# Kernel optimization log

Measured on AMD Instinct MI355X. Metric: run time of the kernel, lower is better.

Reference implementation:

```python
"""Hybrid bidirectional encoder block (DEPTH layers, post-norm DeepNorm).

Each layer:
  proj = x @ w_in                       one combined input projection, columns split into
                                         [q (8x64) | k (2x64) | v (2x64) | u (512) | v_g (512)]
  attn = windowed GQA (|t-s| <= 128) with ALiBi bias and per-head sink logit, banded 128-blocks
  sgu  = chunked spatial gating: u * (W_s LN(v_g) + b) per 128-position chunk, 8 channel groups
  mix  = concat(RMSNorm(attn), RMSNorm(sgu)) @ w_out
  x    = LN1(alpha * x + mix)
  x    = LN2(alpha * x + relu(x @ w_ff1)^2 @ w_ff2)
Input x: (BATCH, SEQ, D_MODEL) float32. Output: (BATCH, SEQ, D_MODEL).
"""
import jax, jax.numpy as jnp
from jax import lax

D_MODEL = 1024
BATCH = 8
SEQ = 8192
DEPTH = 1

HEAD_DIM = 64
ATTN_WIDTH = D_MODEL // 2
N_Q_HEADS = ATTN_WIDTH // HEAD_DIM
N_KV_HEADS = max(1, N_Q_HEADS // 4)
Q_PER_KV = N_Q_HEADS // N_KV_HEADS
KV_WIDTH = N_KV_HEADS * HEAD_DIM
WINDOW = 128
BLOCK = 128
GMLP_WIDTH = D_MODEL - ATTN_WIDTH
GMLP_GROUPS = GMLP_WIDTH // HEAD_DIM
GMLP_GROUP_DIM = GMLP_WIDTH // GMLP_GROUPS
CHUNK = 128
MIX_WIDTH = ATTN_WIDTH + GMLP_WIDTH
D_FF = 4 * D_MODEL
IN_WIDTH = ATTN_WIDTH + 2 * KV_WIDTH + 2 * GMLP_WIDTH
SPLITS = [ATTN_WIDTH, ATTN_WIDTH + KV_WIDTH, ATTN_WIDTH + 2 * KV_WIDTH,
          ATTN_WIDTH + 2 * KV_WIDTH + GMLP_WIDTH]
ALPHA = (2.0 * DEPTH) ** 0.25
BETA = (8.0 * DEPTH) ** -0.25
LN_EPS = 1e-5
NEG_INF = -1e30


def layer_norm(x, g, b):
    xf = x.astype(jnp.float32)
    mu = jnp.mean(xf, axis=-1, keepdims=True)
    var = jnp.mean(jnp.square(xf - mu), axis=-1, keepdims=True)
    return ((xf - mu) * lax.rsqrt(var + LN_EPS) * g.astype(jnp.float32)
            + b.astype(jnp.float32)).astype(x.dtype)


def rms_norm(x, g):
    xf = x.astype(jnp.float32)
    ms = jnp.mean(jnp.square(xf), axis=-1, keepdims=True)
    return (xf * lax.rsqrt(ms + LN_EPS) * g.astype(jnp.float32)).astype(x.dtype)


def alibi_slopes():
    i = jnp.arange(1, N_Q_HEADS + 1, dtype=jnp.float32)
    return jnp.exp2(-8.0 * i / N_Q_HEADS)


def banded_window_attention(q, k, v, sink):
    B, S = q.shape[0], q.shape[1]
    nb = S // BLOCK
    qb = q.reshape(B, nb, BLOCK, N_KV_HEADS, Q_PER_KV, HEAD_DIM)
    pad = ((0, 0), (BLOCK, BLOCK), (0, 0))
    kp = jnp.pad(k, pad).reshape(B, nb + 2, BLOCK, N_KV_HEADS, HEAD_DIM)
    vp = jnp.pad(v, pad).reshape(B, nb + 2, BLOCK, N_KV_HEADS, HEAD_DIM)
    kb = jnp.concatenate([kp[:, :-2], kp[:, 1:-1], kp[:, 2:]], axis=2)
    vb = jnp.concatenate([vp[:, :-2], vp[:, 1:-1], vp[:, 2:]], axis=2)
    s = jnp.einsum('bnqgrd,bnkgd->bngrqk', qb, kb,
                   preferred_element_type=jnp.float32) * (HEAD_DIM ** -0.5)
    blk = jnp.arange(nb, dtype=jnp.int32)[:, None] * BLOCK
    q_pos = blk + jnp.arange(BLOCK, dtype=jnp.int32)[None, :]
    k_pos = blk - BLOCK + jnp.arange(3 * BLOCK, dtype=jnp.int32)[None, :]
    dist = jnp.abs(q_pos[:, :, None] - k_pos[:, None, :])
    valid = (dist <= WINDOW) & (k_pos[:, None, :] >= 0) & (k_pos[:, None, :] < S)
    slopes = alibi_slopes().reshape(N_KV_HEADS, Q_PER_KV)
    bias = -slopes[None, :, :, None, None] * dist[:, None, None].astype(jnp.float32)
    s = jnp.where(valid[:, None, None], s + bias, NEG_INF)
    sink_b = sink.astype(jnp.float32).reshape(1, 1, N_KV_HEADS, Q_PER_KV, 1, 1)
    m = jnp.maximum(jnp.max(s, axis=-1, keepdims=True), sink_b)
    e = jnp.exp(s - m)
    p = e / (jnp.sum(e, axis=-1, keepdims=True) + jnp.exp(sink_b - m))
    o = jnp.einsum('bngrqk,bnkgd->bnqgrd', p.astype(vb.dtype), vb)
    return o.reshape(B, S, ATTN_WIDTH)


def chunked_spatial_gating(u, vg, ln_g, ln_b, w_s, b_s):
    B, S = u.shape[0], u.shape[1]
    nc = S // CHUNK
    vn = layer_norm(vg, ln_g, ln_b).reshape(B, nc, CHUNK, GMLP_GROUPS, GMLP_GROUP_DIM)
    mixed = jnp.einsum('gts,bnsgc->bntgc', w_s, vn) + b_s.T[None, None, :, :, None]
    return u * mixed.reshape(B, S, GMLP_WIDTH)


def setup_inputs(seed: int = 0) -> dict:
    key = jax.random.key(seed)
    ks = jax.random.split(key, 16)
    f32 = jnp.float32
    L = DEPTH
    x = jax.random.normal(ks[0], (BATCH, SEQ, D_MODEL), f32)
    w_in = jax.random.normal(ks[1], (L, D_MODEL, IN_WIDTH), f32) * D_MODEL ** -0.5
    w_in = w_in.at[:, :, SPLITS[1]:SPLITS[2]].multiply(BETA)
    sink = 0.5 * jax.random.normal(ks[2], (L, N_Q_HEADS), f32)
    gmlp_ln_g = 1.0 + 0.05 * jax.random.normal(ks[3], (L, GMLP_WIDTH), f32)
    gmlp_ln_b = 0.02 * jax.random.normal(ks[4], (L, GMLP_WIDTH), f32)
    w_spatial = jax.random.normal(ks[5], (L, GMLP_GROUPS, CHUNK, CHUNK), f32) * CHUNK ** -0.5
    b_spatial = 1.0 + 0.1 * jax.random.normal(ks[6], (L, GMLP_GROUPS, CHUNK), f32)
    attn_norm_g = 1.0 + 0.05 * jax.random.normal(ks[7], (L, ATTN_WIDTH), f32)
    gmlp_norm_g = 1.0 + 0.05 * jax.random.normal(ks[8], (L, GMLP_WIDTH), f32)
    w_out = jax.random.normal(ks[9], (L, MIX_WIDTH, D_MODEL), f32) * (MIX_WIDTH ** -0.5 * BETA)
    ln1_g = 1.0 + 0.05 * jax.random.normal(ks[10], (L, D_MODEL), f32)
    ln1_b = 0.02 * jax.random.normal(ks[11], (L, D_MODEL), f32)
    w_ff1 = jax.random.normal(ks[12], (L, D_MODEL, D_FF), f32) * (D_MODEL ** -0.5 * BETA)
    w_ff2 = jax.random.normal(ks[13], (L, D_FF, D_MODEL), f32) * (D_FF ** -0.5 * BETA)
    ln2_g = 1.0 + 0.05 * jax.random.normal(ks[14], (L, D_MODEL), f32)
    ln2_b = 0.02 * jax.random.normal(ks[15], (L, D_MODEL), f32)
    return {"x": x, "w_in": w_in, "sink": sink, "gmlp_ln_g": gmlp_ln_g,
            "gmlp_ln_b": gmlp_ln_b, "w_spatial": w_spatial, "b_spatial": b_spatial,
            "attn_norm_g": attn_norm_g, "gmlp_norm_g": gmlp_norm_g, "w_out": w_out,
            "ln1_g": ln1_g, "ln1_b": ln1_b, "w_ff1": w_ff1, "w_ff2": w_ff2,
            "ln2_g": ln2_g, "ln2_b": ln2_b}


def reference(x, w_in, sink, gmlp_ln_g, gmlp_ln_b, w_spatial, b_spatial,
              attn_norm_g, gmlp_norm_g, w_out, ln1_g, ln1_b, w_ff1, w_ff2,
              ln2_g, ln2_b):
    for l in range(DEPTH):
        proj = jnp.einsum('bsd,de->bse', x, w_in[l])
        q, k, v, gu, gv = jnp.split(proj, SPLITS, axis=-1)
        attn = banded_window_attention(q, k, v, sink[l])
        gu = jax.nn.gelu(gu, approximate=False)
        gv = jax.nn.gelu(gv, approximate=False)
        sgu = chunked_spatial_gating(gu, gv, gmlp_ln_g[l], gmlp_ln_b[l],
                                     w_spatial[l], b_spatial[l])
        mixed = jnp.concatenate([rms_norm(attn, attn_norm_g[l]),
                                 rms_norm(sgu, gmlp_norm_g[l])], axis=-1)
        mix_out = jnp.einsum('bse,ed->bsd', mixed, w_out[l])
        x = layer_norm(ALPHA * x + mix_out, ln1_g[l], ln1_b[l])
        h = jnp.square(jax.nn.relu(jnp.einsum('bsd,df->bsf', x, w_ff1[l])))
        ff_out = jnp.einsum('bsf,fd->bsd', h, w_ff2[l])
        x = layer_norm(ALPHA * x + ff_out, ln2_g[l], ln2_b[l])
    return x
```

## Files before the change

kernel.hip:

```cpp
#include <hip/hip_runtime.h>
#include <hip/hip_cooperative_groups.h>
#include <cstdio>
#include <cstdint>
namespace cg = cooperative_groups;
#define MK_N_LAUNCHES 1
namespace pg8 {
#define PG8_LAS __attribute__((address_space(3)))
typedef unsigned short bf16_t;
typedef short bf16x8 __attribute__((ext_vector_type(8)));
typedef float f32x4 __attribute__((ext_vector_type(4)));
typedef unsigned u32x4 __attribute__((ext_vector_type(4)));
constexpr int BM = 256, BK = 64, HALF = 128, HTB = HALF * BK * 2  , STAGE_BYTES = 8 * HTB, NXCD = 8, WGM = 8;

__host__ __device__ __forceinline__ int lds_byte(int r, int c) { const int st = (r >> 4) * 2 + (c >> 5), rr = r & 15, cc = c & 31, ob = rr * 64 + cc * 2; return st * 1024 + (ob ^ (((ob >> 9) & 1) << 5)); }
__host__ __device__ __forceinline__ void stage_rc(int b, int& R, int& C) { const int st = b / 1024, sb = b % 1024, swz = sb ^ (((sb >> 9) & 1) << 5); R = (st >> 1) * 16 + swz / 64; C = (st & 1) * 32 + (swz % 64) / 2; }
__host__ __device__ __forceinline__ int perm32(int rho) { const int n = rho >> 4, i = rho & 15; return 8 * (i >> 2) + 4 * n + (i & 3); }

struct Unit { int pm, pn; };
struct Gemm { const bf16_t* A; const bf16_t* Bt; int M, N, K; };

struct StaticOrder {
    int nM, nN, nwg, G, c;
    __host__ __device__ void init(int M, int N, int G_, int c_) { nM = M / BM; nN = N / BM; nwg = nM * nN; G = G_; c = c_; }
    __host__ __device__ bool next(int i, Unit& u) const {
        const long L = (long)i * G + c; if (L >= nwg) return false;
        int wgid = (int)L; { const int q = nwg / NXCD, r = nwg % NXCD, xcd = wgid % NXCD, off = wgid / NXCD; wgid = (xcd < r ? xcd * (q + 1) : r * (q + 1) + (xcd - r) * q) + off; }
        const int nig = WGM * nN, gid = wgid / nig, fm = gid * WGM, gsz = (nM - fm) < WGM ? (nM - fm) : WGM;
        u.pm = fm + ((wgid % nig) % gsz); u.pn = (wgid % nig) / gsz; return true;
    }
    __device__ __forceinline__ void a_ready(const Unit&) const {}
    __device__ __forceinline__ void done(const Unit&) const {}
};

__device__ __forceinline__ unsigned cvt_pk_bf16(float lo, float hi) { unsigned r; asm volatile("v_cvt_pk_bf16_f32 %0, %1, %2" : "=v"(r) : "v"(lo), "v"(hi)); return r; }
typedef float f32x2 __attribute__((ext_vector_type(2)));
__device__ __forceinline__ f32x2 gelu_pk(f32x2 v) {
    const f32x2 av = __builtin_elementwise_abs(v), d = av * 0.2316418882f + 1.0f;
    f32x2 t; t.x = __builtin_amdgcn_rcpf(d.x); t.y = __builtin_amdgcn_rcpf(d.y);
    f32x2 q = t * 0.5307027145f + (-0.7265760135f); q = q * t + 0.7107068705f; q = q * t + (-0.142248368f); q = q * t + 0.127414796f; q = q * t;
    const f32x2 s = (v * v) * (-0.72134752044f);
    f32x2 e; e.x = __builtin_amdgcn_exp2f(s.x); e.y = __builtin_amdgcn_exp2f(s.y);
    const f32x2 m = v * (q * e), r = v - m;
    f32x2 o; o.x = v.x < 0.f ? m.x : r.x; o.y = v.y < 0.f ? m.y : r.y; return o;
}
typedef unsigned u32x2 __attribute__((ext_vector_type(2)));
typedef __bf16 bf16x2_t __attribute__((ext_vector_type(2)));
__device__ __forceinline__ unsigned cvtpk(float lo, float hi) { f32x2 v = {lo, hi}; bf16x2_t b = __builtin_convertvector(v, bf16x2_t); return __builtin_bit_cast(unsigned, b); }
struct EpiAct {
    static constexpr bool PERM = true, AFTER_DRAIN = false;
    bf16_t* O; int ldc; int mode; float q_scale;
    __device__ __forceinline__ void operator()(const f32x4 (&acc)[2][2][4][2], const Unit& u, int wr, int wc, int fr, int fq) const {
        const int row0 = u.pm * BM + wr * 64 + fr; const int col0 = u.pn * BM + wc * 32 + 8 * fq;
        int act = 2; float sc = 1.f;
        if (mode == 0) { act = (u.pn >= 3) ? 1 : 0; sc = (u.pn < 2) ? q_scale : 1.f; }
#pragma unroll
        for (int ai = 0; ai < 2; ++ai)
#pragma unroll
            for (int m = 0; m < 4; ++m) { bf16_t* rowp = O + (size_t)(row0 + ai * HALF + m * 16) * ldc + col0;
#pragma unroll
                for (int bj = 0; bj < 2; ++bj) { f32x4 v0 = acc[ai][bj][m][0], v1 = acc[ai][bj][m][1];
                    if (act == 1) { f32x2 a = gelu_pk((f32x2){v0[0], v0[1]}), b = gelu_pk((f32x2){v0[2], v0[3]}), c = gelu_pk((f32x2){v1[0], v1[1]}), d = gelu_pk((f32x2){v1[2], v1[3]});
                        v0 = (f32x4){a.x, a.y, b.x, b.y}; v1 = (f32x4){c.x, c.y, d.x, d.y}; }
                    else if (act == 2) {
#pragma unroll
                        for (int k = 0; k < 4; ++k) { const float a = fmaxf(v0[k], 0.f), b = fmaxf(v1[k], 0.f); v0[k] = a * a; v1[k] = b * b; } }
                    else { v0 = v0 * sc; v1 = v1 * sc; }
                    u32x4 w; w.x = cvtpk(v0[0], v0[1]); w.y = cvtpk(v0[2], v0[3]); w.z = cvtpk(v1[0], v1[1]); w.w = cvtpk(v1[2], v1[3]);
                    *(u32x4*)(rowp + bj * HALF) = w; } }
    }
};
struct EpiRes {
    static constexpr bool PERM = false, AFTER_DRAIN = false;
    const float* basef; const bf16_t* baseh; float* out; int ldc; float alpha;
    __device__ __forceinline__ void operator()(const f32x4 (&acc)[2][2][4][2], const Unit& u, int wr, int wc, int fr, int fq) const {
        const int row0 = u.pm * BM + wr * 64 + fr; const int col0 = u.pn * BM + wc * 32 + 4 * fq;
#pragma unroll
        for (int ai = 0; ai < 2; ++ai)
#pragma unroll
            for (int m = 0; m < 4; ++m) { const size_t off = (size_t)(row0 + ai * HALF + m * 16) * ldc + col0;
#pragma unroll
                for (int bj = 0; bj < 2; ++bj)
#pragma unroll
                    for (int n = 0; n < 2; ++n) { const size_t c = off + bj * HALF + n * 16; f32x4 bs;
                        if (basef) bs = *(const f32x4*)(basef + c);
                        else { const u32x2 w = *(const u32x2*)(baseh + c); bs = (f32x4){__uint_as_float(w.x << 16), __uint_as_float(w.x & 0xffff0000u), __uint_as_float(w.y << 16), __uint_as_float(w.y & 0xffff0000u)}; }
                        *(f32x4*)(out + c) = bs * alpha + acc[ai][bj][m][n]; }
                asm volatile("" ::: "memory"); }
    }
};
template <class Epi, class Sched, bool ALIGN_EPI = false, bool SP2 = false>
__device__ __forceinline__ void gemm_phase(PG8_LAS unsigned char* lds, const Gemm g, const Sched& S, const Epi& E) {
    const int tid = threadIdx.x, wid = __builtin_amdgcn_readfirstlane(tid >> 6), lane = tid & 63, wr = wid >> 2, wc = wid & 3, fr = lane & 15, fq = lane >> 4;
    const int K = g.K, nt = K / BK;
    unsigned voffA[2], voffB[2];
#pragma unroll
    for (int i = 0; i < 2; ++i) { int R, C; stage_rc(tid * 16 + i * 8192, R, C); const int Rb = Epi::PERM ? ((R & ~31) + perm32(R & 31)) : R;
        voffA[i] = (unsigned)(R * K + C) * 2u; voffB[i] = (unsigned)(Rb * K + C) * 2u; }
    const size_t kstep = (size_t)(BK * 2);
    const size_t hstep = (size_t)HALF * K * 2;
    const size_t tstep = 2 * hstep;
    const unsigned ldsw = (unsigned)wid * 1024u;
    const int aoff = lds_byte(wr * 64 + fr, fq * 8), boff = lds_byte(wc * 32 + fr, fq * 8);
#define PG8_SA(b, h) (((b) * 2 + (h)) * HTB)
#define PG8_SB(b, h) ((4 + (b) * 2 + (h)) * HTB)
#define PG8_STAGE(bufoff, gbase, voff) do { _Pragma("unroll") for (int _i = 0; _i < 2; ++_i) \
        __builtin_amdgcn_global_load_lds((const unsigned*)((const char*)(gbase) + (voff)[_i]), (PG8_LAS unsigned*)(lds + (bufoff) + ldsw + _i * 8192), 16, 0, 0); } while (0)
#define PG8_LDA(dst, b, h) do { _Pragma("unroll") for (int m = 0; m < 4; ++m) _Pragma("unroll") for (int k = 0; k < 2; ++k) dst[m][k] = *(const PG8_LAS bf16x8*)(lds + PG8_SA(b, h) + aoff + m * 2048 + k * 1024); } while (0)
#define PG8_LDB(dst, b, h) do { _Pragma("unroll") for (int n = 0; n < 2; ++n) _Pragma("unroll") for (int k = 0; k < 2; ++k) dst[n][k] = *(const PG8_LAS bf16x8*)(lds + PG8_SB(b, h) + boff + n * 2048 + k * 1024); } while (0)
#define PG8_MMA(ai, bj, At, Bt) do { __builtin_amdgcn_s_setprio(1); _Pragma("unroll") for (int m = 0; m < 4; ++m) _Pragma("unroll") for (int n = 0; n < 2; ++n) _Pragma("unroll") for (int k = 0; k < 2; ++k) \
        acc[ai][bj][m][n] = __builtin_amdgcn_mfma_f32_16x16x32_bf16(Bt[n][k], At[m][k], acc[ai][bj][m][n], 0, 0, 0); __builtin_amdgcn_s_setprio(0); } while (0)
#define PG8_WAIT_V(n) asm volatile("s_waitcnt vmcnt(" #n ")" ::: "memory")
#define PG8_WAIT_L(n) asm volatile("s_waitcnt lgkmcnt(" #n ")" ::: "memory")
#define PG8_BAR __builtin_amdgcn_s_barrier()
#define PG8_SCHED __builtin_amdgcn_sched_barrier(0)
    Unit cur, nxt; int ui = 0;
    if (!S.next(0, cur)) return;
    f32x4 acc[2][2][4][2];
#pragma unroll
    for (int a = 0; a < 2; ++a)
#pragma unroll
        for (int b = 0; b < 2; ++b)
#pragma unroll
            for (int m = 0; m < 4; ++m)
#pragma unroll
                for (int n = 0; n < 2; ++n) acc[a][b][m][n] = (f32x4){0.f, 0.f, 0.f, 0.f};
    bf16x8 At[4][2], B0[2][2], B1[2][2];
    const char* cA = (const char*)g.A + (size_t)cur.pm * tstep; const char* cB = (const char*)g.Bt + (size_t)cur.pn * tstep;
    S.a_ready(cur);
    if constexpr (SP2) {
        PG8_STAGE(PG8_SB(0, 0), cB, voffB); PG8_STAGE(PG8_SB(0, 1), cB + hstep, voffB); PG8_STAGE(PG8_SA(0, 0), cA, voffA); PG8_STAGE(PG8_SA(0, 1), cA + hstep, voffA);
        if (wr == 1) PG8_BAR;
        PG8_WAIT_V(2); PG8_BAR;
        PG8_STAGE(PG8_SB(1, 0), cB + kstep, voffB); PG8_STAGE(PG8_SA(1, 0), cA + kstep, voffA); PG8_STAGE(PG8_SB(1, 1), cB + hstep + kstep, voffB);
        PG8_WAIT_V(6); PG8_BAR;
    } else {
        PG8_STAGE(PG8_SB(0, 0), cB, voffB); PG8_STAGE(PG8_SA(0, 0), cA, voffA); PG8_STAGE(PG8_SB(0, 1), cB + hstep, voffB); PG8_STAGE(PG8_SA(0, 1), cA + hstep, voffA);
        if (wr == 1) PG8_BAR;
        PG8_WAIT_V(4); PG8_BAR;
        PG8_STAGE(PG8_SB(1, 0), cB + kstep, voffB); PG8_STAGE(PG8_SA(1, 0), cA + kstep, voffA); PG8_STAGE(PG8_SB(1, 1), cB + hstep + kstep, voffB);
        PG8_WAIT_V(6); PG8_BAR;
    }
    for (;;) {
        const bool has_next = S.next(ui + 1, nxt);
        const char* nA = has_next ? (const char*)g.A + (size_t)nxt.pm * tstep : cA; const char* nB = has_next ? (const char*)g.Bt + (size_t)nxt.pn * tstep : cB;
        for (int t = 0; t < nt; t += 2) {
            const bool last = (t == nt - 2);
            const char* a1 = cA + (size_t)(t + 1) * kstep;
            const char* a2 = last ? nA : cA + (size_t)(t + 2) * kstep; const char* b2 = last ? nB : cB + (size_t)(t + 2) * kstep;
            const char* a3 = a2 + kstep; const char* b3 = b2 + kstep;
            if (last && has_next) S.a_ready(nxt);
            if constexpr (SP2) {
            PG8_LDB(B0, 0, 0); PG8_LDB(B1, 0, 1); PG8_SCHED; PG8_LDA(At, 0, 0); PG8_STAGE(PG8_SA(1, 1), a1 + hstep, voffA);
            PG8_WAIT_V(8); PG8_WAIT_L(0); PG8_BAR; PG8_MMA(0, 0, At, B0); PG8_MMA(0, 1, At, B1); PG8_BAR; PG8_SCHED;
            PG8_LDA(At, 0, 1); PG8_STAGE(PG8_SB(0, 0), b2, voffB); PG8_STAGE(PG8_SB(0, 1), b2 + hstep, voffB); PG8_STAGE(PG8_SA(0, 0), a2, voffA);
            PG8_WAIT_V(8); PG8_WAIT_L(0); PG8_BAR; PG8_MMA(1, 0, At, B0); PG8_MMA(1, 1, At, B1); PG8_BAR; PG8_SCHED;
            PG8_LDB(B0, 1, 0); PG8_LDB(B1, 1, 1); PG8_SCHED; PG8_LDA(At, 1, 0); PG8_STAGE(PG8_SA(0, 1), a2 + hstep, voffA);
            PG8_WAIT_V(8); PG8_WAIT_L(0); PG8_BAR; PG8_MMA(0, 0, At, B0); PG8_MMA(0, 1, At, B1); PG8_BAR; PG8_SCHED;
            PG8_LDA(At, 1, 1); PG8_STAGE(PG8_SB(1, 0), b3, voffB); PG8_STAGE(PG8_SB(1, 1), b3 + hstep, voffB); PG8_STAGE(PG8_SA(1, 0), a3, voffA);
            PG8_WAIT_V(8); PG8_WAIT_L(0); PG8_BAR; PG8_MMA(1, 0, At, B0); PG8_MMA(1, 1, At, B1); PG8_BAR; PG8_SCHED;
            } else {
            PG8_LDB(B0, 0, 0); PG8_SCHED; PG8_LDA(At, 0, 0); PG8_STAGE(PG8_SA(1, 1), a1 + hstep, voffA);
            PG8_WAIT_L(8); PG8_BAR; PG8_WAIT_L(0); PG8_MMA(0, 0, At, B0); PG8_BAR; PG8_SCHED;
            PG8_LDB(B1, 0, 1); PG8_STAGE(PG8_SB(0, 0), b2, voffB);
            PG8_BAR; PG8_WAIT_L(0); PG8_MMA(0, 1, At, B1); PG8_BAR;
            PG8_LDA(At, 0, 1); PG8_STAGE(PG8_SA(0, 0), a2, voffA);
            PG8_BAR; PG8_WAIT_L(0); PG8_MMA(1, 0, At, B0); PG8_BAR; PG8_SCHED;
            PG8_STAGE(PG8_SB(0, 1), b2 + hstep, voffB);
            PG8_WAIT_V(6); PG8_BAR; PG8_MMA(1, 1, At, B1); PG8_BAR;
            PG8_LDB(B0, 1, 0); PG8_SCHED; PG8_LDA(At, 1, 0); PG8_STAGE(PG8_SA(0, 1), a2 + hstep, voffA);
            PG8_WAIT_L(8); PG8_BAR; PG8_WAIT_L(0); PG8_MMA(0, 0, At, B0); PG8_BAR; PG8_SCHED;
            PG8_LDB(B1, 1, 1); PG8_STAGE(PG8_SB(1, 0), b3, voffB);
            PG8_BAR; PG8_WAIT_L(0); PG8_MMA(0, 1, At, B1); PG8_BAR;
            PG8_LDA(At, 1, 1); PG8_STAGE(PG8_SA(1, 0), a3, voffA);
            PG8_BAR; PG8_WAIT_L(0); PG8_MMA(1, 0, At, B0); PG8_BAR; PG8_SCHED;
            PG8_STAGE(PG8_SB(1, 1), b3 + hstep, voffB);
            PG8_WAIT_V(6); PG8_BAR; PG8_MMA(1, 1, At, B1); PG8_BAR;
            }
        }
        if constexpr (ALIGN_EPI) { if (wr == 0) PG8_BAR; }
        if constexpr (!Epi::AFTER_DRAIN) { E(acc, cur, wr, wc, fr, fq); S.done(cur); }
        if (!has_next) break;
#pragma unroll
        for (int a = 0; a < 2; ++a)
#pragma unroll
            for (int b = 0; b < 2; ++b)
#pragma unroll
                for (int m = 0; m < 4; ++m)
#pragma unroll
                    for (int n = 0; n < 2; ++n) acc[a][b][m][n] = (f32x4){0.f, 0.f, 0.f, 0.f};
        cur = nxt; cA = nA; cB = nB; ++ui;
        if constexpr (ALIGN_EPI) { if (wr == 1) PG8_BAR; }
    }
    PG8_WAIT_V(0);
    if constexpr (!ALIGN_EPI) { if (wr == 0) PG8_BAR; }
    PG8_BAR;
    if constexpr (Epi::AFTER_DRAIN) { E.fused(acc, cur, wr, wc, fr, fq, lds, wid, lane); S.done(cur); }
#undef PG8_SA
#undef PG8_SB
#undef PG8_STAGE
#undef PG8_LDA
#undef PG8_LDB
#undef PG8_MMA
#undef PG8_WAIT_V
#undef PG8_WAIT_L
#undef PG8_BAR
#undef PG8_SCHED
}
}

constexpr int BATCH = 8, SEQ = 8192, DM = 1024, MROWS = BATCH * SEQ, NIN = 1792, FF = 4096;
constexpr int COL_K = 512, COL_V = 640, COL_U = 768, COL_VG = 1280;
constexpr float ALPHA = 1.18920711500272f;
constexpr float LN_EPS = 1e-5f, LOG2E = 1.4426950408889634f, QSCALE = 0.125f * LOG2E;
constexpr int NWAVES = 8, NTHREADS = NWAVES * 64;
constexpr int LDS_BYTES = 147456;
#ifndef MK_N_LAUNCHES
#define MK_N_LAUNCHES 1
#endif
constexpr int N_PHASES = 8;

constexpr size_t MiB = 1u << 20;
constexpr size_t WS_WIN = 2 * MiB, WS_WOUT = 6 * MiB, WS_WF1 = 8 * MiB, WS_WF2 = 16 * MiB, WS_WSP = 24 * MiB;
constexpr size_t WS_X1 = 32 * MiB;
constexpr size_t WS_XB = 160 * MiB;
constexpr size_t WS_PROJ = 288 * MiB;
constexpr size_t WS_MIX = 512 * MiB;
constexpr size_t WS_H = 512 * MiB;
constexpr size_t WS_END = 1024 * MiB;

typedef unsigned short bf16_t;
typedef short bf16x8 __attribute__((ext_vector_type(8)));
typedef short s16x4 __attribute__((ext_vector_type(4)));
typedef float f32x4 __attribute__((ext_vector_type(4)));
typedef float f32x16 __attribute__((ext_vector_type(16)));
typedef unsigned u32x4 __attribute__((ext_vector_type(4)));
typedef unsigned u32x2 __attribute__((ext_vector_type(2)));
#define LAS __attribute__((address_space(3)))
using pg8::cvtpk;
__device__ __forceinline__ float bflo(unsigned w) { return __uint_as_float(w << 16); }
__device__ __forceinline__ float bfhi(unsigned w) { return __uint_as_float(w & 0xffff0000u); }
__device__ __forceinline__ float wave_sum(float v) {
#pragma unroll
    for (int o = 1; o < 64; o <<= 1) v += __shfl_xor(v, o);
    return v;
}

__device__ __forceinline__ void p0_transpose_item(const float* W, int K, int N, bf16_t* WT, LAS float* scr, int item, int lane) {
    const int nblk = N / 32, kb = item / nblk, nb = item % nblk, k0 = 64 * kb, n0 = 32 * nb;
#pragma unroll 8
    for (int i = 0; i < 32; ++i) { const int kk = 2 * i + (lane >> 5); scr[kk * 33 + (lane & 31)] = W[(size_t)(k0 + kk) * N + n0 + (lane & 31)]; }
    asm volatile("s_waitcnt lgkmcnt(0)" ::: "memory");
    const int c = lane & 7;
#pragma unroll
    for (int j = 0; j < 4; ++j) { const int n = (lane >> 3) + 8 * j; const LAS float* s = scr + (8 * c) * 33 + n;
        u32x4 o; o.x = cvtpk(s[0 * 33], s[1 * 33]); o.y = cvtpk(s[2 * 33], s[3 * 33]); o.z = cvtpk(s[4 * 33], s[5 * 33]); o.w = cvtpk(s[6 * 33], s[7 * 33]);
        *(u32x4*)(WT + (size_t)(n0 + n) * K + k0 + 8 * c) = o; }
    asm volatile("s_waitcnt lgkmcnt(0)" ::: "memory");
}
__device__ __forceinline__ void row_to_bf16(const float* xrow, bf16_t* orow, int lane) {
    const f32x4* xr = (const f32x4*)xrow + lane; u32x2* o8 = (u32x2*)orow + lane;
    f32x4 v[4];
#pragma unroll
    for (int j = 0; j < 4; ++j) v[j] = xr[64 * j];
#pragma unroll
    for (int j = 0; j < 4; ++j) { u32x2 w; w.x = cvtpk(v[j].x, v[j].y); w.y = cvtpk(v[j].z, v[j].w); o8[64 * j] = w; }
}
__device__ __forceinline__ void ln_row(const float* xrow, const f32x4 (&g)[4], const f32x4 (&b)[4], bf16_t* oh, float* of, int lane) {
    const f32x4* xr = (const f32x4*)xrow + lane;
    f32x4 v[4]; float s = 0.f;
#pragma unroll
    for (int j = 0; j < 4; ++j) { v[j] = xr[64 * j]; s += (v[j].x + v[j].y) + (v[j].z + v[j].w); }
    const float mean = wave_sum(s) * (1.f / DM); float s2 = 0.f;
#pragma unroll
    for (int j = 0; j < 4; ++j) { v[j] = v[j] - mean; s2 += (v[j].x * v[j].x + v[j].y * v[j].y) + (v[j].z * v[j].z + v[j].w * v[j].w); }
    const float rstd = 1.f / sqrtf(wave_sum(s2) * (1.f / DM) + LN_EPS);
#pragma unroll
    for (int j = 0; j < 4; ++j) { const f32x4 o = v[j] * rstd * g[j] + b[j];
        if (oh) { u32x2 w; w.x = cvtpk(o.x, o.y); w.y = cvtpk(o.z, o.w); ((u32x2*)oh + lane)[64 * j] = w; }
        else ((f32x4*)of + lane)[64 * j] = o; }
}

namespace mix {
constexpr int KS = 144, VS = 192;
constexpr int OFF_K = 0, OFF_V = 384 * KS;
constexpr int VNS = 1088;
constexpr int OFF_SSQA = 128 * VNS;
constexpr int OFF_SSQ8 = OFF_SSQA + 1024;
static_assert(OFF_V + 384 * VS <= OFF_SSQA && OFF_SSQ8 + 4096 <= LDS_BYTES, "P2 LDS map");

__device__ __forceinline__ bf16x8 tr_frag(const LAS unsigned char* p0, const LAS unsigned char* p1) {
    const s16x4 lo = __builtin_bit_cast(s16x4, __builtin_amdgcn_ds_read_tr16_b64_v4i16((LAS s16x4*)p0));
    const s16x4 hi = __builtin_bit_cast(s16x4, __builtin_amdgcn_ds_read_tr16_b64_v4i16((LAS s16x4*)p1));
    return (bf16x8){lo[0], lo[1], lo[2], lo[3], hi[0], hi[1], hi[2], hi[3]};
}
#define MFMA32(a, b, c) __builtin_amdgcn_mfma_f32_32x32x16_bf16((a), (b), (c), 0, 0, 0)

__device__ __forceinline__ void kv_fetch(u32x4 (&pk)[6], u32x4 (&pv)[6], const bf16_t* __restrict__ proj, int b, int n, int g, int tid) {
#pragma unroll
    for (int i = 0; i < 6; ++i) { const int c = tid + NTHREADS * i, j = c >> 3, ch = c & 7, kpos = n * 128 - 128 + j;
        pk[i] = (u32x4){0u, 0u, 0u, 0u}; pv[i] = (u32x4){0u, 0u, 0u, 0u};
        if (kpos >= 0 && kpos < SEQ) { const bf16_t* src = proj + ((size_t)b * SEQ + kpos) * NIN + COL_K + g * 64 + ch * 8; pk[i] = *(const u32x4*)src; pv[i] = *(const u32x4*)(src + (COL_V - COL_K)); } }
}
__device__ __forceinline__ void kv_commit(LAS unsigned char* lds, const u32x4 (&pk)[6], const u32x4 (&pv)[6], int tid) {
#pragma unroll
    for (int i = 0; i < 6; ++i) { const int c = tid + NTHREADS * i, j = c >> 3, ch = c & 7;
        *(LAS u32x4*)(lds + OFF_K + j * KS + ch * 16) = pk[i]; *(LAS u32x4*)(lds + OFF_V + j * VS + ch * 16) = pv[i]; }
}
__device__ __forceinline__ void attn_unit(LAS unsigned char* lds, const bf16_t* __restrict__ proj, bf16_t* __restrict__ mixed, const float* __restrict__ sink, const float* __restrict__ ga, int b, int n) {
    int tid = threadIdx.x; asm volatile("" : "+v"(tid));
    const int lane = tid & 63, r32 = lane & 31, h = lane >> 5, wid = __builtin_amdgcn_readfirstlane(tid >> 6), qs = wid & 3, hp = wid >> 2;
    const size_t row0 = (size_t)b * SEQ + (size_t)n * 128;
    const int qrel = 32 * qs + r32;
    const bf16_t* qrow = proj + (row0 + qrel) * NIN;
    const int grp = lane >> 4, i16 = lane & 15, qq = i16 >> 2, pp = i16 & 3;
    const int vlane = (4 * h + qq) * VS + (16 * (grp & 1) + 4 * pp) * 2;
    const int klane = r32 * KS + h * 16;
    unsigned held[4][16]; float ssq = 0.f;
    u32x4 pk[6], pv[6];
    kv_fetch(pk, pv, proj, b, n, 0, tid);
    const int kt_lo = (n == 0) ? ((4 - qs) > 0 ? 4 - qs : 0) : 0;
    const int kt_hi = (n == SEQ / 128 - 1) ? ((8 - qs) < 9 ? 8 - qs : 9) : 9;
#pragma unroll
    for (int g = 0; g < 2; ++g) {
        bf16x8 qr[4];
#pragma unroll
        for (int d0 = 0; d0 < 4; ++d0) qr[d0] = *(const bf16x8*)(qrow + (4 * g + 2 * hp) * 64 + d0 * 16 + h * 8);
        __syncthreads();
        kv_commit(lds, pk, pv, tid);
        if (g == 0) kv_fetch(pk, pv, proj, b, n, 1, tid);
        __syncthreads();
#pragma unroll
        for (int hh = 0; hh < 2; ++hh) {
            const int head = 4 * g + 2 * hp + hh;
            if (hh == 1) {
#pragma unroll
                for (int d0 = 0; d0 < 4; ++d0) qr[d0] = *(const bf16x8*)(qrow + head * 64 + d0 * 16 + h * 8); }
            float m = sink[head] * LOG2E, l = (h == 0) ? 1.f : 0.f;
            f32x16 o0 = {}, o1 = {};
// ... 95 lines not shown
            const f32x16& a = (e >> 1) ? a1 : a0; const int rq = 2 * (e & 1);
            const float v0 = bflo(x0) * (a[4 * rq + 0] + bs), v1 = bfhi(x0) * (a[4 * rq + 1] + bs), v2 = bflo(x1) * (a[4 * rq + 2] + bs), v3 = bfhi(x1) * (a[4 * rq + 3] + bs);
            const float v4 = bflo(y0) * (a[4 * rq + 4] + bs), v5 = bfhi(y0) * (a[4 * rq + 5] + bs), v6 = bflo(y1) * (a[4 * rq + 6] + bs), v7 = bfhi(y1) * (a[4 * rq + 7] + bs);
            ss += ((v0 * v0 + v1 * v1) + (v2 * v2 + v3 * v3)) + ((v4 * v4 + v5 * v5) + (v6 * v6 + v7 * v7));
            hv[tb][4 * e + 0] = cvtpk(v0, v1); hv[tb][4 * e + 1] = cvtpk(v2, v3); hv[tb][4 * e + 2] = cvtpk(v4, v5); hv[tb][4 * e + 3] = cvtpk(v6, v7); }
        ss += __shfl_xor(ss, 32); if (h == 0) ssq8[g * 128 + t] = ss;
        if (tb < 3) {
#pragma unroll
            for (int ks = 0; ks < 8; ++ks) wf[ks] = wn[ks]; }
    }
    __syncthreads();
#pragma unroll
    for (int tb = 0; tb < 4; ++tb) {
        const int t = 32 * tb + r32;
        float tot = 0.f;
#pragma unroll
        for (int gg = 0; gg < 8; ++gg) tot += ssq8[gg * 128 + t];
        const float rstd = 1.f / sqrtf(tot * (1.f / 512.f) + LN_EPS);
        bf16_t* orow = mixed + (row0 + t) * DM + 512 + 64 * g + 8 * h;
#pragma unroll
        for (int e = 0; e < 4; ++e) { const int db = e >> 1, rq = 2 * (e & 1);
            const f32x4 ge = *(const f32x4*)(gn + 64 * g + 32 * db + 8 * rq + 4 * h), go = *(const f32x4*)(gn + 64 * g + 32 * db + 8 * rq + 8 + 4 * h);
            const unsigned w0 = hv[tb][4 * e + 0], w1 = hv[tb][4 * e + 1], w2 = hv[tb][4 * e + 2], w3 = hv[tb][4 * e + 3];
            unsigned x0 = cvtpk(bflo(w0) * rstd * ge.x, bfhi(w0) * rstd * ge.y), x1 = cvtpk(bflo(w1) * rstd * ge.z, bfhi(w1) * rstd * ge.w);
            unsigned y0 = cvtpk(bflo(w2) * rstd * go.x, bfhi(w2) * rstd * go.y), y1 = cvtpk(bflo(w3) * rstd * go.z, bfhi(w3) * rstd * go.w);
            swap32(x0, y0); swap32(x1, y1);
            *(u32x4*)(orow + 16 * e) = (u32x4){x0, x1, y0, y1}; }
    }
}
__device__ __forceinline__ void sgu_unit(LAS unsigned char* lds, const bf16_t* __restrict__ proj, bf16_t* __restrict__ mixed, const float* __restrict__ lng, const float* __restrict__ lnb,
                                         const bf16_t* __restrict__ wsb, const float* __restrict__ bsp, const float* __restrict__ gn, int b, int n) {
    int tid = threadIdx.x; asm volatile("" : "+v"(tid));
    const int lane = tid & 63, wid = __builtin_amdgcn_readfirstlane(tid >> 6);
    const size_t row0 = (size_t)b * SEQ + (size_t)n * 128;
    const f32x4 ga = *(const f32x4*)(lng + lane * 8), gb = *(const f32x4*)(lng + lane * 8 + 4), ba = *(const f32x4*)(lnb + lane * 8), bb = *(const f32x4*)(lnb + lane * 8 + 4);
    u32x4 vw[8];
#pragma unroll
    for (int i = 0; i < 8; ++i) vw[i] = *(const u32x4*)(proj + (row0 + wid * 16 + i) * NIN + COL_VG + lane * 8);
    __syncthreads();
#pragma unroll
    for (int hb = 0; hb < 2; ++hb) {
        u32x4 vc[8];
#pragma unroll
        for (int i = 0; i < 8; ++i) vc[i] = vw[i];
        if (hb == 0) {
#pragma unroll
            for (int i = 0; i < 8; ++i) vw[i] = *(const u32x4*)(proj + (row0 + wid * 16 + 8 + i) * NIN + COL_VG + lane * 8); }
#pragma unroll
        for (int i = 0; i < 8; ++i) { const int t = wid * 16 + hb * 8 + i; const u32x4 w = vc[i];
            float v[8] = {bflo(w.x), bfhi(w.x), bflo(w.y), bfhi(w.y), bflo(w.z), bfhi(w.z), bflo(w.w), bfhi(w.w)};
            float s = 0.f;
#pragma unroll
            for (int k = 0; k < 8; ++k) s += v[k];
            const float mean = wave_sum(s) * (1.f / 512.f); float s2 = 0.f;
#pragma unroll
            for (int k = 0; k < 8; ++k) { v[k] -= mean; s2 += v[k] * v[k]; }
            const float rstd = 1.f / sqrtf(wave_sum(s2) * (1.f / 512.f) + LN_EPS);
            u32x4 o; o.x = cvtpk(v[0] * rstd * ga.x + ba.x, v[1] * rstd * ga.y + ba.y); o.y = cvtpk(v[2] * rstd * ga.z + ba.z, v[3] * rstd * ga.w + ba.w);
            o.z = cvtpk(v[4] * rstd * gb.x + bb.x, v[5] * rstd * gb.y + bb.y); o.w = cvtpk(v[6] * rstd * gb.z + bb.z, v[7] * rstd * gb.w + bb.w);
            *(LAS u32x4*)(lds + t * VNS + lane * 16) = o; }
    }
    __syncthreads();
    sgu_compute(lds, proj, mixed, wsb, bsp, gn, row0);
}
}

struct Args { const float* in[16]; float* out; unsigned char* ws; int ph_lo, ph_hi; };
__global__ void __launch_bounds__(NTHREADS, 2) fwd_kernel(Args args) {
    extern __shared__ __attribute__((aligned(16))) unsigned char lds_raw[];
    LAS unsigned char* lds = (LAS unsigned char*)lds_raw;
    cg::grid_group grid = cg::this_grid();
    int tid = threadIdx.x; asm volatile("" : "+v"(tid));
    const int lane = tid & 63, wave = __builtin_amdgcn_readfirstlane(tid >> 6);
    const int G = gridDim.x, bx = blockIdx.x;
    const int vcu = (G % 8 == 0) ? (bx % 8) * (G / 8) + bx / 8 : bx;
    const int gw = vcu * NWAVES + wave, NGW = G * NWAVES;
    unsigned char* ws = args.ws;
    const float* x = args.in[0]; const float* w_in = args.in[1]; const float* sink = args.in[2]; const float* lng = args.in[3]; const float* lnb = args.in[4];
    const float* w_sp = args.in[5]; const float* b_sp = args.in[6]; const float* ga = args.in[7]; const float* gn = args.in[8]; const float* w_out = args.in[9];
    const float* ln1g = args.in[10]; const float* ln1b = args.in[11]; const float* w_f1 = args.in[12]; const float* w_f2 = args.in[13]; const float* ln2g = args.in[14]; const float* ln2b = args.in[15];
    bf16_t* WIN = (bf16_t*)(ws + WS_WIN); bf16_t* WOUT = (bf16_t*)(ws + WS_WOUT); bf16_t* WF1 = (bf16_t*)(ws + WS_WF1); bf16_t* WF2 = (bf16_t*)(ws + WS_WF2); bf16_t* WSP = (bf16_t*)(ws + WS_WSP);
    bf16_t* X1 = (bf16_t*)(ws + WS_X1); bf16_t* XB = (bf16_t*)(ws + WS_XB); bf16_t* PROJ = (bf16_t*)(ws + WS_PROJ); bf16_t* MIX = (bf16_t*)(ws + WS_MIX); bf16_t* HB = (bf16_t*)(ws + WS_H);
    float* out = args.out;
    const int lo = args.ph_lo, hi = args.ph_hi;
#define IN(k) (lo <= (k) && (k) < hi)
#define SEAM(k) do { if (IN(k) && IN((k) + 1)) grid.sync(); } while (0)
#ifndef PROBE_PHASE
#define PROBE_PHASE -1
#endif
#define REPS(k) for (int rep_ = 0; rep_ < ((k) == PROBE_PHASE ? 2 : 1); ++rep_, ((k) == PROBE_PHASE && rep_ == 1 ? grid.sync() : (void)0))

    REPS(0) if (IN(0)) {
        LAS float* scr = (LAS float*)(lds + wave * 16384);
        constexpr int I_IN = (DM / 64) * (NIN / 32), I_OUT = (DM / 64) * (DM / 32), I_F1 = (DM / 64) * (FF / 32), I_F2 = (FF / 64) * (DM / 32), I_SP = 8 * 128 * 128 / 512;
        constexpr int NITEMS = I_IN + I_OUT + I_F1 + I_F2 + I_SP;
        for (int it = gw; it < NITEMS; it += NGW) {
            int r = it;
            if (r < I_IN) { p0_transpose_item(w_in, DM, NIN, WIN, scr, r, lane); continue; } r -= I_IN;
            if (r < I_OUT) { p0_transpose_item(w_out, DM, DM, WOUT, scr, r, lane); continue; } r -= I_OUT;
            if (r < I_F1) { p0_transpose_item(w_f1, DM, FF, WF1, scr, r, lane); continue; } r -= I_F1;
            if (r < I_F2) { p0_transpose_item(w_f2, FF, DM, WF2, scr, r, lane); continue; } r -= I_F2;
            { const int sg = r >> 5, stb = (r >> 3) & 3, sks = r & 7;
              const float* src = w_sp + ((size_t)(sg * 128 + 32 * stb + (lane & 31))) * 128 + 16 * sks + 8 * (lane >> 5); const f32x4 a = *(const f32x4*)src, b = *(const f32x4*)(src + 4);
              u32x4 o; o.x = cvtpk(a.x, a.y); o.y = cvtpk(a.z, a.w); o.z = cvtpk(b.x, b.y); o.w = cvtpk(b.z, b.w); *(u32x4*)(WSP + (size_t)r * 512 + lane * 8) = o; }
        }
        for (int m = gw; m < MROWS; m += NGW) row_to_bf16(x + (size_t)m * DM, XB + (size_t)m * DM, lane);
    }
    SEAM(0);
    REPS(1) if (IN(1)) {
        pg8::Gemm g{XB, WIN, MROWS, NIN, DM}; pg8::StaticOrder S; S.init(MROWS, NIN, G, bx);
        pg8::EpiAct E{PROJ, NIN, 0, QSCALE};
        pg8::gemm_phase<pg8::EpiAct, pg8::StaticOrder, true, true>(lds, g, S, E);
    }
    SEAM(1);
    REPS(2) if (IN(2)) {
        constexpr int NU = BATCH * (SEQ / 128);
        const int per = (NU + G - 1) / G;
        for (int i = 0; i < per; ++i) { const int u = vcu * per + i; if (u >= NU) break;
            const int b = u / (SEQ / 128), n = u % (SEQ / 128);
#ifndef PROBE_P2
#define PROBE_P2 0
#endif
            for (int rp = 0; rp < (PROBE_P2 == 1 ? 2 : 1); ++rp) mix::attn_unit(lds, PROJ, MIX, sink, ga, b, n);
            for (int rp = 0; rp < (PROBE_P2 == 2 ? 2 : 1); ++rp) mix::sgu_unit(lds, PROJ, MIX, lng, lnb, WSP, b_sp, gn, b, n); }
    }
    SEAM(2);
    REPS(3) if (IN(3)) {
        pg8::Gemm g{MIX, WOUT, MROWS, DM, DM}; pg8::StaticOrder S; S.init(MROWS, DM, G, bx);
        pg8::EpiRes E{x, nullptr, out, DM, ALPHA};
        pg8::gemm_phase<pg8::EpiRes, pg8::StaticOrder, true, true>(lds, g, S, E);
    }
    SEAM(3);
    REPS(4) if (IN(4)) {
        f32x4 g4[4], b4[4];
#pragma unroll
        for (int j = 0; j < 4; ++j) { g4[j] = ((const f32x4*)ln1g + lane)[64 * j]; b4[j] = ((const f32x4*)ln1b + lane)[64 * j]; }
        for (int m = gw; m < MROWS; m += NGW) ln_row(out + (size_t)m * DM, g4, b4, X1 + (size_t)m * DM, nullptr, lane);
    }
    SEAM(4);
    REPS(5) if (IN(5)) {
        pg8::Gemm g{X1, WF1, MROWS, FF, DM}; pg8::StaticOrder S; S.init(MROWS, FF, G, bx);
        pg8::EpiAct E{HB, FF, 1, 1.f};
        pg8::gemm_phase<pg8::EpiAct, pg8::StaticOrder, true, true>(lds, g, S, E);
    }
    SEAM(5);
    REPS(6) if (IN(6)) {
        pg8::Gemm g{HB, WF2, MROWS, DM, FF}; pg8::StaticOrder S; S.init(MROWS, DM, G, bx);
        pg8::EpiRes E{nullptr, X1, out, DM, ALPHA};
        pg8::gemm_phase<pg8::EpiRes, pg8::StaticOrder, true, true>(lds, g, S, E);
    }
    SEAM(6);
    REPS(7) if (IN(7)) {
        f32x4 g4[4], b4[4];
#pragma unroll
        for (int j = 0; j < 4; ++j) { g4[j] = ((const f32x4*)ln2g + lane)[64 * j]; b4[j] = ((const f32x4*)ln2b + lane)[64 * j]; }
        for (int m = gw; m < MROWS; m += NGW) ln_row(out + (size_t)m * DM, g4, b4, nullptr, out + (size_t)m * DM, lane);
    }
#undef IN
#undef SEAM
}

extern "C" void kernel_launch(void* const* d_in, const int* in_sizes, int n_in, void* d_out, int out_size, void* d_ws, size_t ws_size, hipStream_t stream) {
    static int grid = 0;
    if (grid == 0) {
        if (n_in != 16 || in_sizes[0] != MROWS * DM || out_size != MROWS * DM || ws_size < WS_END) {
            fprintf(stderr, "kernel_launch: unexpected shapes (n_in %d, in0 %d, out %d, ws %zu); nothing launched\n", n_in, n_in > 0 ? in_sizes[0] : -1, out_size, ws_size); grid = -1; return; }
        int dev = 0, cus = 0, per_cu = 0;
        if (hipGetDevice(&dev) != hipSuccess || hipDeviceGetAttribute(&cus, hipDeviceAttributeMultiprocessorCount, dev) != hipSuccess) { grid = -1; return; }
        if (hipFuncSetAttribute((const void*)fwd_kernel, hipFuncAttributeMaxDynamicSharedMemorySize, LDS_BYTES) != hipSuccess) { fprintf(stderr, "kernel_launch: hipFuncSetAttribute failed\n"); grid = -1; return; }
        if (hipOccupancyMaxActiveBlocksPerMultiprocessor(&per_cu, (const void*)fwd_kernel, NTHREADS, LDS_BYTES) != hipSuccess || per_cu < 1) { fprintf(stderr, "kernel_launch: occupancy query says %d blocks per CU\n", per_cu); per_cu = 1; }
        (void)hipGetLastError();
        grid = cus * per_cu;
    }
    if (grid < 0) return;
    Args a{};
    for (int i = 0; i < 16; ++i) a.in[i] = (const float*)d_in[i];
    a.out = (float*)d_out; a.ws = (unsigned char*)d_ws;
    if (MK_N_LAUNCHES == 1) {
        a.ph_lo = 0; a.ph_hi = N_PHASES;
        void* kargs[] = {&a};
        const hipError_t e = hipLaunchCooperativeKernel((const void*)fwd_kernel, dim3(grid), dim3(NTHREADS), kargs, LDS_BYTES, stream);
        if (e != hipSuccess) fprintf(stderr, "kernel_launch: cooperative launch failed: %s (grid %d)\n", hipGetErrorString(e), grid);
    } else {
        for (int k = 0; k < N_PHASES; ++k) { a.ph_lo = k; a.ph_hi = k + 1;
            hipLaunchKernelGGL(fwd_kernel, dim3(grid), dim3(NTHREADS), LDS_BYTES, stream, a); }
    }
}
```

Baseline: 1.935 ms.

## Fold LN1 into out-proj epilogue stats and FF1 weights, removing LN phase

The out-projection GEMM epilogue now writes the un-normalized residual as bf16 and accumulates per-row partial sum and sum-of-squares in LDS, so the separate LN1 row pass is removed. LN1's gamma is folded into the transposed FF1 weights, and the column sums of gamma·W and beta·W are precomputed. The FF-up epilogue applies the mean and rstd correction before relu², and the FF-down epilogue rebuilds the normalized residual from the stored stats. This saves a full read and write of the fp32 activation and one grid sync. In exchange it feeds un-normalized bf16 values to the GEMM and computes variance as E[x²]-mean², which may cost accuracy.

```diff
diff --git a/kernel.hip b/kernel.hip
--- a/kernel.hip
+++ b/kernel.hip
@@ -85,6 +85,84 @@
                         if (basef) bs = *(const f32x4*)(basef + c);
                         else { const u32x2 w = *(const u32x2*)(baseh + c); bs = (f32x4){__uint_as_float(w.x << 16), __uint_as_float(w.x & 0xffff0000u), __uint_as_float(w.y << 16), __uint_as_float(w.y & 0xffff0000u)}; }
                         *(f32x4*)(out + c) = bs * alpha + acc[ai][bj][m][n]; }
+                asm volatile("" ::: "memory"); }
+    }
+};
+struct EpiLnStat {
+    static constexpr bool PERM = false, AFTER_DRAIN = false;
+    const float* basef; bf16_t* V; float* stats; int ldc; float alpha; PG8_LAS unsigned char* xl;
+    __device__ __forceinline__ void operator()(const f32x4 (&acc)[2][2][4][2], const Unit& u, int wr, int wc, int fr, int fq) const {
+        PG8_LAS f32x2* P = (PG8_LAS f32x2*)xl;
+        const int row0 = u.pm * BM + wr * 64 + fr; const int col0 = u.pn * BM + wc * 32 + 4 * fq;
+#pragma unroll
+        for (int ai = 0; ai < 2; ++ai)
+#pragma unroll
+            for (int m = 0; m < 4; ++m) { const size_t off = (size_t)(row0 + ai * HALF + m * 16) * ldc + col0; float s = 0.f, q = 0.f;
+#pragma unroll
+                for (int bj = 0; bj < 2; ++bj)
+#pragma unroll
+                    for (int n = 0; n < 2; ++n) { const size_t c = off + bj * HALF + n * 16; const f32x4 bs = *(const f32x4*)(basef + c); const f32x4 v = bs * alpha + acc[ai][bj][m][n];
+                        s += (v[0] + v[1]) + (v[2] + v[3]); q += (v[0] * v[0] + v[1] * v[1]) + (v[2] * v[2] + v[3] * v[3]);
+                        u32x2 w; w.x = cvtpk(v[0], v[1]); w.y = cvtpk(v[2], v[3]); *(u32x2*)(V + c) = w; }
+                s += __shfl_xor(s, 16); s += __shfl_xor(s, 32); q += __shfl_xor(q, 16); q += __shfl_xor(q, 32);
+                if (fq == 0) P[(ai * HALF + wr * 64 + m * 16 + fr) * 4 + wc] = (f32x2){s, q};
+                asm volatile("" ::: "memory"); }
+        asm volatile("s_waitcnt lgkmcnt(0)" ::: "memory"); __builtin_amdgcn_s_barrier(); asm volatile("" ::: "memory");
+        const int tid = threadIdx.x;
+        if (tid < BM) { const f32x2 a = P[tid * 4 + 0], b = P[tid * 4 + 1], c = P[tid * 4 + 2], d = P[tid * 4 + 3];
+            *(f32x2*)(stats + ((size_t)(u.pm * BM + tid) * 4 + u.pn) * 2) = (f32x2){(a.x + b.x) + (c.x + d.x), (a.y + b.y) + (c.y + d.y)}; }
+    }
+};
+__device__ __forceinline__ void row_stats(const float* stats, int row, float eps, float& rstd, float& rm) {
+    const f32x4 s0 = *(const f32x4*)(stats + (size_t)row * 8), s1 = *(const f32x4*)(stats + (size_t)row * 8 + 4);
+    const float S = (s0[0] + s0[2]) + (s1[0] + s1[2]), Q = (s0[1] + s0[3]) + (s1[1] + s1[3]);
+    const float mean = S * (1.f / 1024.f), var = fmaxf(Q * (1.f / 1024.f) - mean * mean, 0.f);
+    rstd = 1.f / sqrtf(var + eps); rm = rstd * mean;
+}
+struct EpiFfUp {
+    static constexpr bool PERM = true, AFTER_DRAIN = false;
+    bf16_t* O; int ldc; const float* stats; const float* cg; const float* cb; float eps;
+    __device__ __forceinline__ void operator()(const f32x4 (&acc)[2][2][4][2], const Unit& u, int wr, int wc, int fr, int fq) const {
+        const int row0 = u.pm * BM + wr * 64 + fr; const int col0 = u.pn * BM + wc * 32 + 8 * fq;
+        f32x4 cgv[2][2], cbv[2][2];
+#pragma unroll
+        for (int bj = 0; bj < 2; ++bj)
+#pragma unroll
+            for (int n = 0; n < 2; ++n) { cgv[bj][n] = *(const f32x4*)(cg + col0 + bj * HALF + 4 * n); cbv[bj][n] = *(const f32x4*)(cb + col0 + bj * HALF + 4 * n); }
+#pragma unroll
+        for (int ai = 0; ai < 2; ++ai)
+#pragma unroll
+            for (int m = 0; m < 4; ++m) { const int row = row0 + ai * HALF + m * 16; float rstd, rm; row_stats(stats, row, eps, rstd, rm);
+                bf16_t* rowp = O + (size_t)row * ldc + col0;
+#pragma unroll
+                for (int bj = 0; bj < 2; ++bj) { f32x4 v0 = acc[ai][bj][m][0] * rstd + (cbv[bj][0] - cgv[bj][0] * rm), v1 = acc[ai][bj][m][1] * rstd + (cbv[bj][1] - cgv[bj][1] * rm);
+#pragma unroll
+                    for (int k = 0; k < 4; ++k) { const float a = fmaxf(v0[k], 0.f), b = fmaxf(v1[k], 0.f); v0[k] = a * a; v1[k] = b * b; }
+                    u32x4 w; w.x = cvtpk(v0[0], v0[1]); w.y = cvtpk(v0[2], v0[3]); w.z = cvtpk(v1[0], v1[1]); w.w = cvtpk(v1[2], v1[3]);
+                    *(u32x4*)(rowp + bj * HALF) = w; } }
+    }
+};
+struct EpiFfDown {
+    static constexpr bool PERM = false, AFTER_DRAIN = false;
+    const bf16_t* V; const float* stats; const float* g; const float* b; float* out; int ldc; float alpha, eps;
+    __device__ __forceinline__ void operator()(const f32x4 (&acc)[2][2][4][2], const Unit& u, int wr, int wc, int fr, int fq) const {
+        const int row0 = u.pm * BM + wr * 64 + fr; const int col0 = u.pn * BM + wc * 32 + 4 * fq;
+        f32x4 gv[2][2], bv[2][2];
+#pragma unroll
+        for (int bj = 0; bj < 2; ++bj)
+#pragma unroll
+            for (int n = 0; n < 2; ++n) { gv[bj][n] = *(const f32x4*)(g + col0 + bj * HALF + n * 16) * alpha; bv[bj][n] = *(const f32x4*)(b + col0 + bj * HALF + n * 16) * alpha; }
+#pragma unroll
+        for (int ai = 0; ai < 2; ++ai)
+#pragma unroll
+            for (int m = 0; m < 4; ++m) { const int row = row0 + ai * HALF + m * 16; float rstd, rm; row_stats(stats, row, eps, rstd, rm);
+                const size_t off = (size_t)row * ldc + col0;
+#pragma unroll
+                for (int bj = 0; bj < 2; ++bj)
+#pragma unroll
+                    for (int n = 0; n < 2; ++n) { const size_t c = off + bj * HALF + n * 16; const u32x2 w = *(const u32x2*)(V + c);
+                        const f32x4 vv = (f32x4){__uint_as_float(w.x << 16), __uint_as_float(w.x & 0xffff0000u), __uint_as_float(w.y << 16), __uint_as_float(w.y & 0xffff0000u)};
+                        *(f32x4*)(out + c) = (vv * rstd - rm) * gv[bj][n] + bv[bj][n] + acc[ai][bj][m][n]; }
                 asm volatile("" ::: "memory"); }
     }
 };
@@ -217,10 +295,13 @@
 #ifndef MK_N_LAUNCHES
 #define MK_N_LAUNCHES 1
 #endif
-constexpr int N_PHASES = 8;
+constexpr int N_PHASES = 7;
 
 constexpr size_t MiB = 1u << 20;
 constexpr size_t WS_WIN = 2 * MiB, WS_WOUT = 6 * MiB, WS_WF1 = 8 * MiB, WS_WF2 = 16 * MiB, WS_WSP = 24 * MiB;
+constexpr size_t WS_STAT1 = 26 * MiB;
+constexpr size_t WS_CGP = 28 * MiB, WS_CBP = WS_CGP + 256 * 1024;
+constexpr size_t WS_CG = 29 * MiB, WS_CB = WS_CG + 16 * 1024;
 constexpr size_t WS_X1 = 32 * MiB;
 constexpr size_t WS_XB = 160 * MiB;
 constexpr size_t WS_PROJ = 288 * MiB;
@@ -254,6 +335,25 @@
 #pragma unroll
     for (int j = 0; j < 4; ++j) { const int n = (lane >> 3) + 8 * j; const LAS float* s = scr + (8 * c) * 33 + n;
         u32x4 o; o.x = cvtpk(s[0 * 33], s[1 * 33]); o.y = cvtpk(s[2 * 33], s[3 * 33]); o.z = cvtpk(s[4 * 33], s[5 * 33]); o.w = cvtpk(s[6 * 33], s[7 * 33]);
+        *(u32x4*)(WT + (size_t)(n0 + n) * K + k0 + 8 * c) = o; }
+    asm volatile("s_waitcnt lgkmcnt(0)" ::: "memory");
+}
+__device__ __forceinline__ void p0_transpose_ff1(const float* W, const float* g, const float* b, bf16_t* WT, float* cgp, float* cbp, LAS float* scr, int item, int lane) {
+    constexpr int K = DM, N = FF;
+    const int nblk = N / 32, kb = item / nblk, nb = item % nblk, k0 = 64 * kb, n0 = 32 * nb;
+#pragma unroll 8
+    for (int i = 0; i < 32; ++i) { const int kk = 2 * i + (lane >> 5); scr[kk * 33 + (lane & 31)] = W[(size_t)(k0 + kk) * N + n0 + (lane & 31)]; }
+    asm volatile("s_waitcnt lgkmcnt(0)" ::: "memory");
+    { const int n = lane & 31, hf = lane >> 5; float sg = 0.f, sb = 0.f;
+#pragma unroll 8
+      for (int kk = 0; kk < 32; ++kk) { const int k = hf * 32 + kk; const float w = scr[k * 33 + n]; sg += g[k0 + k] * w; sb += b[k0 + k] * w; }
+      sg += __shfl_xor(sg, 32); sb += __shfl_xor(sb, 32);
+      if (hf == 0) { cgp[(size_t)kb * N + n0 + n] = sg; cbp[(size_t)kb * N + n0 + n] = sb; } }
+    const int c = lane & 7;
+    const f32x4 ga = *(const f32x4*)(g + k0 + 8 * c), gb = *(const f32x4*)(g + k0 + 8 * c + 4);
+#pragma unroll
+    for (int j = 0; j < 4; ++j) { const int n = (lane >> 3) + 8 * j; const LAS float* s = scr + (8 * c) * 33 + n;
+        u32x4 o; o.x = cvtpk(s[0 * 33] * ga.x, s[1 * 33] * ga.y); o.y = cvtpk(s[2 * 33] * ga.z, s[3 * 33] * ga.w); o.z = cvtpk(s[4 * 33] * gb.x, s[5 * 33] * gb.y); o.w = cvtpk(s[6 * 33] * gb.z, s[7 * 33] * gb.w);
         *(u32x4*)(WT + (size_t)(n0 + n) * K + k0 + 8 * c) = o; }
     asm volatile("s_waitcnt lgkmcnt(0)" ::: "memory");
 }
@@ -515,6 +615,7 @@
     bf16_t* WIN = (bf16_t*)(ws + WS_WIN); bf16_t* WOUT = (bf16_t*)(ws + WS_WOUT); bf16_t* WF1 = (bf16_t*)(ws + WS_WF1); bf16_t* WF2 = (bf16_t*)(ws + WS_WF2); bf16_t* WSP = (bf16_t*)(ws + WS_WSP);
     bf16_t* X1 = (bf16_t*)(ws + WS_X1); bf16_t* XB = (bf16_t*)(ws + WS_XB); bf16_t* PROJ = (bf16_t*)(ws + WS_PROJ); bf16_t* MIX = (bf16_t*)(ws + WS_MIX); bf16_t* HB = (bf16_t*)(ws + WS_H);
     float* out = args.out;
+    float* STAT1 = (float*)(ws + WS_STAT1); float* CGP = (float*)(ws + WS_CGP); float* CBP = (float*)(ws + WS_CBP); float* CG = (float*)(ws + WS_CG); float* CB = (float*)(ws + WS_CB);
     const int lo = args.ph_lo, hi = args.ph_hi;
 #define IN(k) (lo <= (k) && (k) < hi)
 #define SEAM(k) do { if (IN(k) && IN((k) + 1)) grid.sync(); } while (0)
@@ -531,7 +632,7 @@
             int r = it;
             if (r < I_IN) { p0_transpose_item(w_in, DM, NIN, WIN, scr, r, lane); continue; } r -= I_IN;
             if (r < I_OUT) { p0_transpose_item(w_out, DM, DM, WOUT, scr, r, lane); continue; } r -= I_OUT;
-            if (r < I_F1) { p0_transpose_item(w_f1, DM, FF, WF1, scr, r, lane); continue; } r -= I_F1;
+            if (r < I_F1) { p0_transpose_ff1(w_f1, ln1g, ln1b, WF1, CGP, CBP, scr, r, lane); continue; } r -= I_F1;
             if (r < I_F2) { p0_transpose_item(w_f2, FF, DM, WF2, scr, r, lane); continue; } r -= I_F2;
             { const int sg = r >> 5, stb = (r >> 3) & 3, sks = r & 7;
               const float* src = w_sp + ((size_t)(sg * 128 + 32 * stb + (lane & 31))) * 128 + 16 * sks + 8 * (lane >> 5); const f32x4 a = *(const f32x4*)src, b = *(const f32x4*)(src + 4);
@@ -541,6 +642,10 @@
     }
     SEAM(0);
     REPS(1) if (IN(1)) {
+        for (int n = gw * 64 + lane; n < 2 * FF; n += NGW * 64) { const int which = n / FF, nn = n % FF; const float* src = which ? CBP : CGP; float acc = 0.f;
+#pragma unroll
+            for (int kb = 0; kb < 16; ++kb) acc += src[(size_t)kb * FF + nn];
+            (which ? CB : CG)[nn] = acc; }
         pg8::Gemm g{XB, WIN, MROWS, NIN, DM}; pg8::StaticOrder S; S.init(MROWS, NIN, G, bx);
         pg8::EpiAct E{PROJ, NIN, 0, QSCALE};
         pg8::gemm_phase<pg8::EpiAct, pg8::StaticOrder, true, true>(lds, g, S, E);
@@ -560,30 +665,23 @@
     SEAM(2);
     REPS(3) if (IN(3)) {
         pg8::Gemm g{MIX, WOUT, MROWS, DM, DM}; pg8::StaticOrder S; S.init(MROWS, DM, G, bx);
-        pg8::EpiRes E{x, nullptr, out, DM, ALPHA};
-        pg8::gemm_phase<pg8::EpiRes, pg8::StaticOrder, true, true>(lds, g, S, E);
+        pg8::EpiLnStat E{x, X1, STAT1, DM, ALPHA, lds + 131072};
+        pg8::gemm_phase<pg8::EpiLnStat, pg8::StaticOrder, true, true>(lds, g, S, E);
     }
     SEAM(3);
     REPS(4) if (IN(4)) {
-        f32x4 g4[4], b4[4];
-#pragma unroll
-        for (int j = 0; j < 4; ++j) { g4[j] = ((const f32x4*)ln1g + lane)[64 * j]; b4[j] = ((const f32x4*)ln1b + lane)[64 * j]; }
-        for (int m = gw; m < MROWS; m += NGW) ln_row(out + (size_t)m * DM, g4, b4, X1 + (size_t)m * DM, nullptr, lane);
+        pg8::Gemm g{X1, WF1, MROWS, FF, DM}; pg8::StaticOrder S; S.init(MROWS, FF, G, bx);
+        pg8::EpiFfUp E{HB, FF, STAT1, CG, CB, LN_EPS};
+        pg8::gemm_phase<pg8::EpiFfUp, pg8::StaticOrder, true, true>(lds, g, S, E);
     }
     SEAM(4);
     REPS(5) if (IN(5)) {
-        pg8::Gemm g{X1, WF1, MROWS, FF, DM}; pg8::StaticOrder S; S.init(MROWS, FF, G, bx);
-        pg8::EpiAct E{HB, FF, 1, 1.f};
-        pg8::gemm_phase<pg8::EpiAct, pg8::StaticOrder, true, true>(lds, g, S, E);
+        pg8::Gemm g{HB, WF2, MROWS, DM, FF}; pg8::StaticOrder S; S.init(MROWS, DM, G, bx);
+        pg8::EpiFfDown E{X1, STAT1, ln1g, ln1b, out, DM, ALPHA, LN_EPS};
+        pg8::gemm_phase<pg8::EpiFfDown, pg8::StaticOrder, true, true>(lds, g, S, E);
     }
     SEAM(5);
     REPS(6) if (IN(6)) {
-        pg8::Gemm g{HB, WF2, MROWS, DM, FF}; pg8::StaticOrder S; S.init(MROWS, DM, G, bx);
-        pg8::EpiRes E{nullptr, X1, out, DM, ALPHA};
-        pg8::gemm_phase<pg8::EpiRes, pg8::StaticOrder, true, true>(lds, g, S, E);
-    }
-    SEAM(6);
-    REPS(7) if (IN(7)) {
         f32x4 g4[4], b4[4];
 #pragma unroll
         for (int j = 0; j < 4; ++j) { g4[j] = ((const f32x4*)ln2g + lane)[64 * j]; b4[j] = ((const f32x4*)ln2b + lane)[64 * j]; }
```

Result: faster. 1.887 ms (-2.5%).
